# Optimization experiments

Hardware: AMD Instinct MI355X
Metric: run time of the kernel (lower is better)

The kernel has to match this reference:

```python
"""Hybrid causal decoder trunk, DEPTH layers over all SEQ positions.

Even layers: one combined input projection whose columns feed two parallel mixers,
  A = chunked causal gMLP spatial gating (4 channel groups x 128, chunks of 128 positions)
  B = RWKV-7 time mixing (8 heads x 64, data-dependent decay, vector-valued delta-rule state)
  outputs concatenated -> one output projection.
Odd layers: C = dilated sliding-window attention (16 heads x 64, NoPE), every head uses the
  three (window, dilation) patterns (128,1), (512,4), (2048,16) with keys gathered by stride,
  the three partial attentions combined weighted by their softmax denominators.
Every layer: pre-RMSNorm mixer + residual, then pre-RMSNorm gated FFN with causal depthwise
conv (width 3) between up-projection and activation + residual. Final RMSNorm.
Input x: (BATCH, SEQ, D_MODEL) float32. Output: (BATCH, SEQ, D_MODEL).
"""
import jax, jax.numpy as jnp
from jax import lax
import numpy as np

D_MODEL = 1024
BATCH = 1
SEQ = 16384
DEPTH = 2

N_EVEN = (DEPTH + 1) // 2
N_ODD = DEPTH // 2

A_WIDTH = D_MODEL // 2
A_GROUP = 128
A_GROUPS = A_WIDTH // A_GROUP
A_CHUNK = 128
LN_EPS = 1e-5
B_WIDTH = D_MODEL // 2
B_HEAD = 64
B_HEADS = B_WIDTH // B_HEAD
LORA_W = 64
LORA_A = 64
LORA_G = 128
GN_EPS = 64e-5
SHIFT_W = 3 * B_WIDTH + LORA_W + LORA_A + LORA_G
EVEN_IN = 2 * A_WIDTH + SHIFT_W
C_HEAD = 64
C_HEADS = D_MODEL // C_HEAD
C_PATTERNS = ((128, 1), (512, 4), (2048, 16))
Q_BLOCK = 128
NEG_INF = -1e30
D_FF = 2816
CONV_WIDTH = 3
RMS_EPS = 1e-6


def rmsnorm(x, g):
    xf = x.astype(jnp.float32)
    y = xf * lax.rsqrt(jnp.mean(xf * xf, axis=-1, keepdims=True) + RMS_EPS)
    return (y * g.astype(jnp.float32)).astype(x.dtype)


def shift_prev(h):
    return jnp.pad(h, ((0, 0), (1, 0), (0, 0)))[:, :-1]


def chunked_spatial_gating(u, v, ln_g, ln_b, w_s, b_s):
    bsz, t_len, _ = v.shape
    vf = v.astype(jnp.float32)
    mean = jnp.mean(vf, axis=-1, keepdims=True)
    var = jnp.mean(jnp.square(vf - mean), axis=-1, keepdims=True)
    vn = (vf - mean) * lax.rsqrt(var + LN_EPS) * ln_g.astype(jnp.float32) + ln_b.astype(jnp.float32)
    vc = vn.reshape(bsz, t_len // A_CHUNK, A_CHUNK, A_GROUPS, A_GROUP)
    causal = jnp.tril(jnp.ones((A_CHUNK, A_CHUNK), jnp.float32))
    mixed = jnp.einsum('gts,bnsgc->bntgc', w_s.astype(jnp.float32) * causal, vc)
    mixed = mixed + b_s.astype(jnp.float32).T[None, None, :, :, None]
    return u * mixed.reshape(bsz, t_len, A_WIDTH).astype(u.dtype)


def rwkv7_time_mix(p, mu, w0, w2, a0, a2, g2, k_k, k_a, r_k, gn_g, gn_b):
    bsz, t_len, _ = p.shape
    p = p + (shift_prev(p) - p) * mu
    cuts = np.cumsum([B_WIDTH, B_WIDTH, B_WIDTH, LORA_W, LORA_A])
    r, k, v, lw, la, lg = jnp.split(p, [int(c) for c in cuts], axis=-1)
    w = -jax.nn.softplus(-(w0 + jnp.tanh(lw) @ w2)) - 0.5
    decay = jnp.exp(-jnp.exp(w.astype(jnp.float32)))
    a = jax.nn.sigmoid(a0 + la @ a2)
    g = jax.nn.sigmoid(lg) @ g2

    def heads(z):
        return z.reshape(bsz, t_len, B_HEADS, B_HEAD).astype(jnp.float32)

    kk = heads(k * k_k)
    kk = kk * lax.rsqrt(jnp.maximum(jnp.sum(kk * kk, -1, keepdims=True), 1e-24))
    k = k * (1.0 + (a - 1.0) * k_a)
    rh, kh, vh, ah, wh = heads(r), heads(k), heads(v), heads(a), decay.reshape(bsz, t_len, B_HEADS, B_HEAD)

    def step(S, inp):
        r_t, w_t, k_t, v_t, kk_t, a_t = inp
        sa = jnp.einsum('bhvk,bhk->bhv', S, -kk_t)
        S = (S * w_t[:, :, None, :] + sa[..., None] * (kk_t * a_t)[:, :, None, :]
             + v_t[..., None] * k_t[:, :, None, :])
        return S, jnp.einsum('bhvk,bhk->bhv', S, r_t)

    tm = lambda z: jnp.swapaxes(z, 0, 1)
    S0 = jnp.zeros((bsz, B_HEADS, B_HEAD, B_HEAD), jnp.float32)
    _, o = lax.scan(step, S0, (tm(rh), tm(wh), tm(kh), tm(vh), tm(kk), tm(ah)))
    o = tm(o)
    mean = jnp.mean(o, -1, keepdims=True)
    var = jnp.mean(jnp.square(o - mean), -1, keepdims=True)
    o = ((o - mean) * lax.rsqrt(var + GN_EPS) * gn_g.reshape(B_HEADS, B_HEAD).astype(jnp.float32)
         + gn_b.reshape(B_HEADS, B_HEAD).astype(jnp.float32))
    bonus = jnp.sum(rh * kh * r_k.astype(jnp.float32), -1, keepdims=True) * vh
    out = (o + bonus).reshape(bsz, t_len, B_WIDTH).astype(p.dtype)
    return out * g


def dilated_attention(q, k, v):
    bsz, t_len = q.shape[:2]
    qf = q.astype(jnp.float32) * (C_HEAD ** -0.5)
    kf = k.astype(jnp.float32)
    vf = v.astype(jnp.float32)

    def block(t0):
        qb = lax.dynamic_slice_in_dim(qf, t0, Q_BLOCK, axis=1)
        i = t0 + jnp.arange(Q_BLOCK)
        outs, lses = [], []
        for window, dil in C_PATTERNS:
            j = jnp.arange(window // dil + 1)
            pos = i[:, None] - dil * j[None, :]
            valid = pos >= 0
            idx = jnp.maximum(pos, 0)
            kg = jnp.take(kf, idx, axis=1)
            vg = jnp.take(vf, idx, axis=1)
            s = jnp.einsum('bihd,bijhd->bhij', qb, kg)
            s = jnp.where(valid[None, None], s, NEG_INF)
            lse = jax.nn.logsumexp(s, axis=-1)
            pr = jnp.exp(s - lse[..., None])
            outs.append(jnp.einsum('bhij,bijhd->bihd', pr, vg))
            lses.append(lse)
        wts = jax.nn.softmax(jnp.stack(lses), axis=0)
        wts = jnp.transpose(wts, (0, 1, 3, 2))[..., None]
        return jnp.sum(wts * jnp.stack(outs), axis=0)

    starts = jnp.arange(t_len // Q_BLOCK) * Q_BLOCK
    ob = lax.map(block, starts)
    out = jnp.swapaxes(ob, 0, 1).reshape(bsz, t_len, C_HEADS * C_HEAD)
    return out.astype(q.dtype)


def conv_glu_ffn(h, w_up, conv_w, conv_b, w_down):
    z = h @ w_up
    z1 = shift_prev(z)
    z2 = shift_prev(z1)
    z = conv_w[0] * z2 + conv_w[1] * z1 + conv_w[2] * z + conv_b
    gate, val = jnp.split(z, 2, axis=-1)
    return (jax.nn.silu(gate) * val) @ w_down


def setup_inputs(seed: int = 0) -> dict:
    key = jax.random.key(seed)
    cnt = [0]

    def nk():
        cnt[0] += 1
        return jax.random.fold_in(key, cnt[0])

    def nrm(shape, scale):
        return scale * jax.random.normal(nk(), shape, jnp.float32)

    def gain(shape):
        return 1.0 + 0.02 * jax.random.normal(nk(), shape, jnp.float32)

    def unif(shape, lo, hi):
        return jax.random.uniform(nk(), shape, jnp.float32, lo, hi)

    D, E, O = D_MODEL, N_EVEN, N_ODD
    return {
        "x": nrm((BATCH, SEQ, D), 1.0),
        "ev_norm": gain((E, D)),
        "ev_w_in": nrm((E, D, EVEN_IN), D ** -0.5),
        "ev_ln_g": gain((E, A_WIDTH)),
        "ev_ln_b": nrm((E, A_WIDTH), 0.02),
        "ev_w_s": nrm((E, A_GROUPS, A_CHUNK, A_CHUNK), A_CHUNK ** -0.5),
        "ev_b_s": gain((E, A_GROUPS, A_CHUNK)),
        "ev_mu": unif((E, SHIFT_W), 0.0, 1.0),
        "ev_w0": unif((E, B_WIDTH), -6.5, -1.5),
        "ev_w2": nrm((E, LORA_W, B_WIDTH), 0.5 * LORA_W ** -0.5),
        "ev_a0": nrm((E, B_WIDTH), 0.1),
        "ev_a2": nrm((E, LORA_A, B_WIDTH), 0.5 * LORA_A ** -0.5),
        "ev_g2": nrm((E, LORA_G, B_WIDTH), LORA_G ** -0.5),
        "ev_k_k": 0.85 + nrm((E, B_WIDTH), 0.02),
        "ev_k_a": gain((E, B_WIDTH)),
        "ev_r_k": nrm((E, B_HEADS, B_HEAD), 0.1),
        "ev_gn_g": gain((E, B_WIDTH)),
        "ev_gn_b": nrm((E, B_WIDTH), 0.02),
        "ev_w_out": nrm((E, D, D), D ** -0.5),
        "od_norm": gain((O, D)),
        "od_w_qkv": nrm((O, D, 3 * D), D ** -0.5),
        "od_w_out": nrm((O, D, D), D ** -0.5),
        "ff_norm": gain((DEPTH, D)),
        "ff_w_up": nrm((DEPTH, D, 2 * D_FF), D ** -0.5),
        "ff_conv_w": nrm((DEPTH, CONV_WIDTH, 2 * D_FF), CONV_WIDTH ** -0.5),
        "ff_conv_b": nrm((DEPTH, 2 * D_FF), 0.02),
        "ff_w_down": nrm((DEPTH, D_FF, D), D_FF ** -0.5),
        "final_norm": gain((D,)),
    }


def reference(x, ev_norm, ev_w_in, ev_ln_g, ev_ln_b, ev_w_s, ev_b_s, ev_mu, ev_w0, ev_w2,
              ev_a0, ev_a2, ev_g2, ev_k_k, ev_k_a, ev_r_k, ev_gn_g, ev_gn_b, ev_w_out,
              od_norm, od_w_qkv, od_w_out, ff_norm, ff_w_up, ff_conv_w, ff_conv_b, ff_w_down,
              final_norm):
    bsz, t_len, _ = x.shape
    for layer in range(DEPTH):
        j = layer // 2
        if layer % 2 == 0:
            h = rmsnorm(x, ev_norm[j])
            p = h @ ev_w_in[j]
            y_a = chunked_spatial_gating(p[..., :A_WIDTH], p[..., A_WIDTH:2 * A_WIDTH],
                                         ev_ln_g[j], ev_ln_b[j], ev_w_s[j], ev_b_s[j])
            y_b = rwkv7_time_mix(p[..., 2 * A_WIDTH:], ev_mu[j], ev_w0[j], ev_w2[j], ev_a0[j],
                                 ev_a2[j], ev_g2[j], ev_k_k[j], ev_k_a[j], ev_r_k[j],
                                 ev_gn_g[j], ev_gn_b[j])
            x = x + jnp.concatenate([y_a, y_b], axis=-1) @ ev_w_out[j]
        else:
            h = rmsnorm(x, od_norm[j])
            qkv = (h @ od_w_qkv[j]).reshape(bsz, t_len, 3, C_HEADS, C_HEAD)
            y = dilated_attention(qkv[:, :, 0], qkv[:, :, 1], qkv[:, :, 2])
            x = x + y @ od_w_out[j]
        x = x + conv_glu_ffn(rmsnorm(x, ff_norm[layer]), ff_w_up[layer], ff_conv_w[layer],
                             ff_conv_b[layer], ff_w_down[layer])
    return rmsnorm(x, final_norm)
```

## Files before the change

kernel.hip:

```cpp
#include <hip/hip_runtime.h>
#include <hip/hip_cooperative_groups.h>
#include <cstdio>
#include <cstdint>
namespace cg = cooperative_groups;
namespace pg8 {
#define PG8_LAS __attribute__((address_space(3)))
typedef unsigned short bf16_t;
typedef short bf16x8 __attribute__((ext_vector_type(8)));
typedef float f32x4 __attribute__((ext_vector_type(4)));
typedef unsigned u32x4 __attribute__((ext_vector_type(4)));
constexpr int BM = 256, BK = 64, HALF = 128, HTB = HALF * BK * 2  , STAGE_BYTES = 8 * HTB, NXCD = 8, WGM = 8;

__host__ __device__ __forceinline__ int lds_byte(int r, int c) { const int st = (r >> 4) * 2 + (c >> 5), rr = r & 15, cc = c & 31, ob = rr * 64 + cc * 2; return st * 1024 + (ob ^ (((ob >> 9) & 1) << 5)); }
__host__ __device__ __forceinline__ void stage_rc(int b, int& R, int& C) { const int st = b / 1024, sb = b % 1024, swz = sb ^ (((sb >> 9) & 1) << 5); R = (st >> 1) * 16 + swz / 64; C = (st & 1) * 32 + (swz % 64) / 2; }
__host__ __device__ __forceinline__ int perm32(int rho) { const int n = rho >> 4, i = rho & 15; return 8 * (i >> 2) + 4 * n + (i & 3); }

struct Unit { int pm, pn; };
struct Gemm { const bf16_t* A; const bf16_t* Bt; int M, N, K; long tA, hA, tB, hB; int remapA; };

struct StaticOrder {
    int nM, nN, nwg, G, c;
    __host__ __device__ void init(int M, int N, int G_, int c_) { nM = M / BM; nN = N / BM; nwg = nM * nN; G = G_; c = c_; }
    __host__ __device__ void init2(int nM_, int nN_, int G_, int c_) { nM = nM_; nN = nN_; nwg = nM * nN; G = G_; c = c_; }
    __host__ __device__ bool next(int i, Unit& u) const {
// ... 603 lines not shown
    AttnFrags fa, fb;
    attn_load<DIL>(fa, Kb, VTc, cp, ns, kA, r, q4);
    attn_load<DIL>(fb, Kb, VTc, cp, ns + 32, kA, r, q4);
    attn_group(fa, ns, nlo, nhi, q4, qf, o, lrun);
    attn_load<DIL>(fa, Kb, VTc, cp, ns + 64, kA, r, q4);
    attn_group(fb, ns + 32, nlo, nhi, q4, qf, o, lrun);
    attn_load<DIL>(fb, Kb, VTc, cp, ns + 96, kA, r, q4);
    attn_group(fa, ns + 64, nlo, nhi, q4, qf, o, lrun);
    attn_load<DIL>(fa, Kb, VTc, cp, ns + 128, kA, r, q4);
    attn_group(fb, ns + 96, nlo, nhi, q4, qf, o, lrun);
    attn_group(fa, ns + 128, nlo, nhi, q4, qf, o, lrun);
    lrun += __shfl_xor(lrun, 16); lrun += __shfl_xor(lrun, 32);
    LAS float* orow = OACC + qloc * 68 + 4 * q4;
#pragma unroll
    for (int dt = 0; dt < 4; ++dt) {
        if (FIRST) *(LAS f32x4*)(orow + 16 * dt) = o[dt];
        else { const f32x4 prev = *(const LAS f32x4*)(orow + 16 * dt); *(LAS f32x4*)(orow + 16 * dt) = prev + o[dt]; }
    }
    if (q4 == 0) { if (FIRST) LACC[qloc] = lrun; else LACC[qloc] += lrun; }
}
__device__ __forceinline__ void attn_item(LAS unsigned char* lds, int item, int tid, int wave, int lane, const bf16* QKV, const bf16* VT1, const bf16* VT4, const bf16* VT16, bf16* AO) {
    const int h = item >> 6, blk = item & 63;
    LAS float* OACC = (LAS float*)lds;
    LAS float* LACC = (LAS float*)(lds + 256 * 68 * 4);
#pragma unroll 1
    for (int a = 0; a < 2; ++a) { const int ti = 2 * wave + a; attn_tile<1, true>(OACC, LACC, QKV, VT1, h, blk, 0, 256 * blk + 16 * ti, 16 * ti, 1, lane); }
    __syncthreads();
#pragma unroll 1
    for (int a = 0; a < 2; ++a) { const int ti = 2 * wave + a, c4 = ti >> 2, jj = ti & 3; attn_tile<4, false>(OACC, LACC, QKV, VT4, h, blk, c4, 64 * blk + 16 * jj, c4 + 64 * jj, 4, lane); }
    __syncthreads();
#pragma unroll 1
    for (int a = 0; a < 2; ++a) { const int ti = 2 * wave + a; attn_tile<16, false>(OACC, LACC, QKV, VT16, h, blk, ti, 16 * blk, ti, 16, lane); }
    __syncthreads();
#pragma unroll
    for (int i = 0; i < 4; ++i) {
        const int idx = tid + 512 * i, q = idx >> 3, j = idx & 7;
        const float inv = 1.0f / LACC[q];
        const f32x4 a0 = *(const LAS f32x4*)(OACC + q * 68 + 8 * j), a1 = *(const LAS f32x4*)(OACC + q * 68 + 8 * j + 4);
        v4u w; w.x = pk2(a0[0] * inv, a0[1] * inv); w.y = pk2(a0[2] * inv, a0[3] * inv); w.z = pk2(a1[0] * inv, a1[1] * inv); w.w = pk2(a1[2] * inv, a1[3] * inv);
        *(v4u*)(AO + (size_t)(256 * blk + q) * D + h * 64 + 8 * j) = w;
    }
    __syncthreads();
}
constexpr int CH_CL = 0, CH_AT = 17408, CH_RT = CH_AT + 9216, CH_BT = CH_RT + 9216, CH_KT = CH_BT + 9216, CH_BHT = CH_KT + 9216, CH_KHT = CH_BHT + 9216, CH_VT = CH_KHT + 9216,
              CH_MABF = CH_VT + 9216, CH_MAK = CH_MABF + 17408, CH_MBR = CH_MAK + 9216, CH_MKR = CH_MBR + 9216, CH_GL = CH_MKR + 9216, CH_MABB = CH_GL + 256, CH_TJ = CH_MABB + 9216, CH_END = CH_TJ + 2048;
static_assert(CH_END <= 147456, "chunk LDS map");
__device__ __forceinline__ void unpack8(const v4u raw, float (&v)[8]) {
    v[0] = __uint_as_float(raw.x << 16); v[1] = __uint_as_float(raw.x & 0xffff0000u); v[2] = __uint_as_float(raw.y << 16); v[3] = __uint_as_float(raw.y & 0xffff0000u);
    v[4] = __uint_as_float(raw.z << 16); v[5] = __uint_as_float(raw.z & 0xffff0000u); v[6] = __uint_as_float(raw.w << 16); v[7] = __uint_as_float(raw.w & 0xffff0000u);
}
__device__ __forceinline__ v4u pack8(const float (&v)[8]) { v4u o; o.x = pk2(v[0], v[1]); o.y = pk2(v[2], v[3]); o.z = pk2(v[4], v[5]); o.w = pk2(v[6], v[7]); return o; }

__device__ __forceinline__ void rwkv_chunk_block(LAS unsigned char* lds, int c, int tid, int wave, int lane, const bf16* P, const RwkvW& W, bf16* VV, bf16* GG, float* BS,
                                                 bf16* PMT, float* SLOC, bf16* QT, float* OLT, bf16* XLG) {
    const int t0 = c * 64;
    bf16* Xg = XLG + (size_t)c * 64 * 256;
    LAS float* CL = (LAS float*)(lds + CH_CL); LAS float* Y5F = (LAS float*)(lds + CH_CL);
    LAS bf16* AT = (LAS bf16*)(lds + CH_AT); LAS bf16* RT = (LAS bf16*)(lds + CH_RT); LAS bf16* BT = (LAS bf16*)(lds + CH_BT); LAS bf16* KT = (LAS bf16*)(lds + CH_KT);
    LAS bf16* UB = BT; LAS bf16* WB = KT;
    LAS bf16* BHT = (LAS bf16*)(lds + CH_BHT); LAS bf16* KHT = (LAS bf16*)(lds + CH_KHT); LAS bf16* VT = (LAS bf16*)(lds + CH_VT);
    LAS float* MABF = (LAS float*)(lds + CH_MABF); LAS bf16* MAK = (LAS bf16*)(lds + CH_MAK); LAS bf16* MBR = (LAS bf16*)(lds + CH_MBR); LAS bf16* MKR = (LAS bf16*)(lds + CH_MKR);
    LAS float* GL = (LAS float*)(lds + CH_GL); LAS bf16* MABB = (LAS bf16*)(lds + CH_MABB); LAS bf16* TJB = (LAS bf16*)(lds + CH_TJ);
    LAS float* LDv = (LAS float*)(lds + CH_AT);
    LAS float* SSP = (LAS float*)(lds + CH_TJ);
    const int r = lane & 15, q4 = lane >> 4, par = wave & 1;
    {
        v4u cur[4], prv[4];
#pragma unroll
        for (int i = 0; i < 4; ++i) {
            const int idx = tid + 512 * i, t = idx >> 5, j8 = (idx & 31) * 8;
            const bf16* p = P + (size_t)(t0 + t) * EIN + 1024 + 1536 + j8;
            cur[i] = *(const v4u*)p;
            if (t0 + t > 0) prv[i] = *(const v4u*)(p - EIN); else { prv[i].x = 0u; prv[i].y = 0u; prv[i].z = 0u; prv[i].w = 0u; }
        }
#pragma unroll
        for (int i = 0; i < 4; ++i) {
            const int idx = tid + 512 * i, t = idx >> 5, j8 = (idx & 31) * 8;
            float cv[8], pv[8], ov[8];
            unpack8(cur[i], cv); unpack8(prv[i], pv);
            const f32x4 m0 = *(const f32x4*)(W.mu + 1536 + j8), m1 = *(const f32x4*)(W.mu + 1536 + j8 + 4);
            const float mu8[8] = {m0.x, m0.y, m0.z, m0.w, m1.x, m1.y, m1.z, m1.w};
#pragma unroll
            for (int e = 0; e < 8; ++e) {
                const float ps = cv[e] + (pv[e] - cv[e]) * mu8[e];
                ov[e] = j8 < 64 ? (1.0f - 2.0f / (1.0f + __expf(2.0f * ps))) : (j8 < 128 ? ps : 1.0f / (1.0f + __expf(-ps)));
            }
            *(v4u*)(Xg + t * 256 + j8) = pack8(ov);
        }
    }
    __threadfence();
    __syncthreads();
    const int tt = wave >> 1;
#pragma unroll 1
    for (int h = 0; h < 8; ++h) {
    const int item = c * 8 + h;
    int tid_o = tid; asm volatile("" : "+v"(tid_o));
    const int tid = tid_o, lane = tid & 63, wave = __builtin_amdgcn_readfirstlane(tid >> 6), r = lane & 15, q4 = lane >> 4, par = wave & 1, tt = wave >> 1;
    (void)lane;
    float kr_[2][4]; unsigned apk[2][2], kpk[2][2], rpk[2][2], vpk[2][2];
    {
        f32x4 aW[2], aA[2], aG[2];
#pragma unroll
        for (int ci = 0; ci < 2; ++ci) { aW[ci] = (f32x4){0.f, 0.f, 0.f, 0.f}; aA[ci] = aW[ci]; aG[ci] = aW[ci]; }
#pragma unroll
        for (int ks = 0; ks < 2; ++ks) {
            const bf16x8 xw = *(const bf16x8*)(Xg + (16 * tt + r) * 256 + ks * 32 + q4 * 8), xa = *(const bf16x8*)(Xg + (16 * tt + r) * 256 + 64 + ks * 32 + q4 * 8);
#pragma unroll
// ... 191 lines not shown
            f32x4 x = (f32x4){0.f, 0.f, 0.f, 0.f};
            x = MFMA16(__builtin_bit_cast(bf16x8, ft), __builtin_bit_cast(bf16x8, fh), x);
            x = MFMA16(__builtin_bit_cast(bf16x8, ft), __builtin_bit_cast(bf16x8, fl), x);
            xb[J][0] = pk2(x[0], x[1]); xb[J][1] = pk2(x[2], x[3]);
            LAS bf16* Xo = (wave < 4) ? (UB + (16 * wave + r) * 72) : (WB + (16 * (wave - 4) + r) * 72);
            v2u w; w.x = xb[J][0]; w.y = xb[J][1];
            *(LAS v2u*)(Xo + 16 * J + 4 * q4) = w;
        }
    }
    __syncthreads();
    {
        const int kind = wave >> 1;
        const LAS bf16* X1; const LAS bf16* Y1; const LAS bf16* X2 = nullptr; const LAS bf16* Y2 = nullptr;
        if (kind == 0) { X1 = UB; Y1 = MBR; X2 = VT; Y2 = MKR; }
        else if (kind == 1) { X1 = BHT; Y1 = UB; X2 = KHT; Y2 = VT; }
        else if (kind == 2) { X1 = WB; Y1 = MBR; }
        else { X1 = WB; Y1 = BHT; }
        f32x4 acc[2][4];
#pragma unroll
        for (int a = 0; a < 2; ++a)
#pragma unroll
            for (int b = 0; b < 4; ++b) acc[a][b] = (f32x4){0.f, 0.f, 0.f, 0.f};
#pragma unroll
        for (int ks = 0; ks < 2; ++ks) {
            bf16x8 xf[2], yf[4];
#pragma unroll
            for (int a = 0; a < 2; ++a) xf[a] = *(const LAS bf16x8*)(X1 + (16 * (2 * par + a) + r) * 72 + ks * 32 + q4 * 8);
#pragma unroll
            for (int b = 0; b < 4; ++b) yf[b] = *(const LAS bf16x8*)(Y1 + (16 * b + r) * 72 + ks * 32 + q4 * 8);
#pragma unroll
            for (int a = 0; a < 2; ++a)
#pragma unroll
                for (int b = 0; b < 4; ++b) acc[a][b] = MFMA16(xf[a], yf[b], acc[a][b]);
        }
        if (kind < 2) {
#pragma unroll
            for (int ks = 0; ks < 2; ++ks) {
                bf16x8 xf[2], yf[4];
#pragma unroll
                for (int a = 0; a < 2; ++a) xf[a] = *(const LAS bf16x8*)(X2 + (16 * (2 * par + a) + r) * 72 + ks * 32 + q4 * 8);
#pragma unroll
                for (int b = 0; b < 4; ++b) yf[b] = *(const LAS bf16x8*)(Y2 + (16 * b + r) * 72 + ks * 32 + q4 * 8);
#pragma unroll
                for (int a = 0; a < 2; ++a)
#pragma unroll
                    for (int b = 0; b < 4; ++b) acc[a][b] = MFMA16(xf[a], yf[b], acc[a][b]);
            }
        }
#pragma unroll
        for (int a = 0; a < 2; ++a)
#pragma unroll
            for (int b = 0; b < 4; ++b) {
                const int i0 = 16 * (2 * par + a) + 4 * q4, j = 16 * b + r;
                if (kind == 0) *(f32x4*)(OLT + ((size_t)item * 64 + j) * 64 + i0) = acc[a][b];
                else if (kind == 1) *(f32x4*)(SLOC + ((size_t)item * 64 + j) * 64 + i0) = acc[a][b];
                else if (kind == 2) {
                    const v2u rw = *(const LAS v2u*)(RT + j * 72 + i0);
                    v2u w; w.x = pk2(acc[a][b][0] + __uint_as_float(rw.x << 16), acc[a][b][1] + __uint_as_float(rw.x & 0xffff0000u));
                    w.y = pk2(acc[a][b][2] + __uint_as_float(rw.y << 16), acc[a][b][3] + __uint_as_float(rw.y & 0xffff0000u));
                    *(v2u*)(QT + ((size_t)item * 64 + j) * 64 + i0) = w;
                } else {
                    f32x4 m = acc[a][b];
#pragma unroll
                    for (int e = 0; e < 4; ++e) if (i0 + e == j) m[e] += GL[j];
                    v2u w; w.x = pk2(m[0], m[1]); w.y = pk2(m[2], m[3]);
                    *(v2u*)(PMT + ((size_t)item * 64 + j) * 64 + i0) = w;
                }
            }
    }
    __syncthreads();
    }
}

struct ScanOps { bf16x8 pf[4][2]; f32x4 sl[4]; };
__device__ __forceinline__ void scan_ops_load(ScanOps& o, int it, int v, int r, int q4, const bf16* PMT, const float* SLOC) {
#pragma unroll
    for (int kt = 0; kt < 4; ++kt) {
        o.sl[kt] = *(const f32x4*)(SLOC + ((size_t)it * 64 + v) * 64 + 16 * kt + 4 * q4);
#pragma unroll
        for (int ks = 0; ks < 2; ++ks) {
            const bf16* p = PMT + ((size_t)it * 64 + 16 * kt + r) * 64 + 32 * ks + 4 * q4;
            const v2u lo = *(const v2u*)p, hi = *(const v2u*)(p + 16);
            v4u w; w.x = lo.x; w.y = lo.y; w.z = hi.x; w.w = hi.y;
            o.pf[kt][ks] = __builtin_bit_cast(bf16x8, w);
        }
    }
}
constexpr int SCAN_NS = 8, SCAN_SLOT = 12288, SCAN_FLAGS = SCAN_NS * SCAN_SLOT;
__device__ __forceinline__ void scan_slot_write(const ScanOps& o, LAS unsigned char* slot, int lane) {
    LAS v4u* p = (LAS v4u*)slot;
#pragma unroll
    for (int kt = 0; kt < 4; ++kt) {
        p[(2 * kt) * 64 + lane] = __builtin_bit_cast(v4u, o.pf[kt][0]); p[(2 * kt + 1) * 64 + lane] = __builtin_bit_cast(v4u, o.pf[kt][1]);
        p[(8 + kt) * 64 + lane] = __builtin_bit_cast(v4u, o.sl[kt]);
    }
}
__device__ __forceinline__ void rwkv_state_scan_wg(LAS unsigned char* lds, int hv, int tid, int wave, int lane, const bf16* PMT, const float* SLOC, bf16* SC) {
    const int h = hv >> 2, vt = hv & 3, r = lane & 15, q4 = lane >> 4, v = 16 * vt + r;
    constexpr int NC = M / 64;
    volatile LAS int* ready = (volatile LAS int*)(lds + SCAN_FLAGS);
    volatile LAS int* consumed = (volatile LAS int*)(lds + SCAN_FLAGS + 64);
    if (tid < 32) ((LAS int*)(lds + SCAN_FLAGS))[tid] = 0;
    __syncthreads();
    if (wave == 0) {
        unsigned hw[4][2], lw[4][2];
#pragma unroll
        for (int kt = 0; kt < 4; ++kt) { hw[kt][0] = 0u; hw[kt][1] = 0u; lw[kt][0] = 0u; lw[kt][1] = 0u; }
        for (int c = 0; c < NC; ++c) {
            const int sl = c & (SCAN_NS - 1);
            while (ready[sl] != c + 1) { }
            asm volatile("" ::: "memory");
            const LAS v4u* p = (const LAS v4u*)(lds + sl * SCAN_SLOT);
            v4u pf[4][2], s4[4];
#pragma unroll
            for (int kt = 0; kt < 4; ++kt) { pf[kt][0] = p[(2 * kt) * 64 + lane]; pf[kt][1] = p[(2 * kt + 1) * 64 + lane]; s4[kt] = p[(8 + kt) * 64 + lane]; }
            asm volatile("s_waitcnt lgkmcnt(0)" ::: "memory");
            if (lane == 0) *consumed = c + 1;
            { bf16* sc = SC + ((size_t)(c * 8 + h) * 64 + v) * 64 + 4 * q4;
#pragma unroll
              for (int kt = 0; kt < 4; ++kt) { v2u w; w.x = hw[kt][0]; w.y = hw[kt][1]; *(v2u*)(sc + 16 * kt) = w; } }
            v4u a0, a1, b0, b1;
            a0.x = hw[0][0]; a0.y = hw[0][1]; a0.z = hw[1][0]; a0.w = hw[1][1]; a1.x = hw[2][0]; a1.y = hw[2][1]; a1.z = hw[3][0]; a1.w = hw[3][1];
            b0.x = lw[0][0]; b0.y = lw[0][1]; b0.z = lw[1][0]; b0.w = lw[1][1]; b1.x = lw[2][0]; b1.y = lw[2][1]; b1.z = lw[3][0]; b1.w = lw[3][1];
            const bf16x8 sh0 = __builtin_bit_cast(bf16x8, a0), sh1 = __builtin_bit_cast(bf16x8, a1), sl0 = __builtin_bit_cast(bf16x8, b0), sl1 = __builtin_bit_cast(bf16x8, b1);
#pragma unroll
            for (int kt = 0; kt < 4; ++kt) {
                f32x4 n = __builtin_bit_cast(f32x4, s4[kt]);
                const bf16x8 p0 = __builtin_bit_cast(bf16x8, pf[kt][0]), p1 = __builtin_bit_cast(bf16x8, pf[kt][1]);
                n = MFMA16(p0, sh0, n); n = MFMA16(p1, sh1, n); n = MFMA16(p0, sl0, n); n = MFMA16(p1, sl1, n);
                hw[kt][0] = pk2(n[0], n[1]); hw[kt][1] = pk2(n[2], n[3]);
                lw[kt][0] = pk2(n[0] - __uint_as_float(hw[kt][0] << 16), n[1] - __uint_as_float(hw[kt][0] & 0xffff0000u));
                lw[kt][1] = pk2(n[2] - __uint_as_float(hw[kt][1] << 16), n[3] - __uint_as_float(hw[kt][1] & 0xffff0000u));
            }
        }
    } else {
        const int j = wave - 1;
        ScanOps A, B, C;
        scan_ops_load(A, j * 8 + h, v, r, q4, PMT, SLOC);
        scan_ops_load(B, (j + 7) * 8 + h, v, r, q4, PMT, SLOC);
        scan_ops_load(C, (j + 14) * 8 + h, v, r, q4, PMT, SLOC);
#define SCAN_PUBLISH(BUF, cc) do { const int c_ = (cc); if (c_ < NC) { \
            while (*consumed < c_ - (SCAN_NS - 1)) __builtin_amdgcn_s_sleep(8);     \
            asm volatile("" ::: "memory"); \
            scan_slot_write(BUF, lds + (c_ & (SCAN_NS - 1)) * SCAN_SLOT, lane); \
            asm volatile("s_waitcnt lgkmcnt(0)" ::: "memory"); \
            if (lane == 0) ready[c_ & (SCAN_NS - 1)] = c_ + 1; \
            if (c_ + 21 < NC) scan_ops_load(BUF, (c_ + 21) * 8 + h, v, r, q4, PMT, SLOC); } } while (0)
        for (int c = j; c < NC; c += 21) { SCAN_PUBLISH(A, c); SCAN_PUBLISH(B, c + 7); SCAN_PUBLISH(C, c + 14); }
#undef SCAN_PUBLISH
    }
    __syncthreads();
}
__device__ __forceinline__ void rwkv_chunk_out(int item, int lane, const bf16* SC, const bf16* QT, const float* OLT, const float* BS, const bf16* VV, const bf16* GG,
                                               const float* gn_g, const float* gn_b, bf16* Y) {
    const int c = item >> 3, h = item & 7, r = lane & 15, q4 = lane >> 4;
    bf16x8 sf[4][2];
#pragma unroll
    for (int vt = 0; vt < 4; ++vt)
#pragma unroll
        for (int ks = 0; ks < 2; ++ks) sf[vt][ks] = *(const bf16x8*)(SC + ((size_t)item * 64 + 16 * vt + r) * 64 + 32 * ks + 8 * q4);
    f32x4 gg4[4], gb4[4];
#pragma unroll
    for (int vt = 0; vt < 4; ++vt) { gg4[vt] = *(const f32x4*)(gn_g + h * 64 + 16 * vt + 4 * q4); gb4[vt] = *(const f32x4*)(gn_b + h * 64 + 16 * vt + 4 * q4); }
    for (int tt = 0; tt < 4; ++tt) {
        const int tl = 16 * tt + r, t = c * 64 + tl;
        bf16x8 qf[2];
#pragma unroll
        for (int ks = 0; ks < 2; ++ks) qf[ks] = *(const bf16x8*)(QT + ((size_t)item * 64 + tl) * 64 + 32 * ks + 8 * q4);
        f32x4 o[4]; float s = 0.f;
#pragma unroll
        for (int vt = 0; vt < 4; ++vt) {
            o[vt] = *(const f32x4*)(OLT + ((size_t)item * 64 + tl) * 64 + 16 * vt + 4 * q4);
            o[vt] = MFMA16(sf[vt][0], qf[0], o[vt]); o[vt] = MFMA16(sf[vt][1], qf[1], o[vt]);
            s += (o[vt][0] + o[vt][1]) + (o[vt][2] + o[vt][3]);
        }
        s += __shfl_xor(s, 16); s += __shfl_xor(s, 32);
        const float mean = s * (1.f / 64.f);
        float qv = 0.f;
#pragma unroll
        for (int vt = 0; vt < 4; ++vt) { o[vt] = o[vt] - mean; qv += (o[vt][0] * o[vt][0] + o[vt][1] * o[vt][1]) + (o[vt][2] * o[vt][2] + o[vt][3] * o[vt][3]); }
        qv += __shfl_xor(qv, 16); qv += __shfl_xor(qv, 32);
        const float rstd = 1.0f / sqrtf(qv * (1.f / 64.f) + 64e-5f);
        const float bon = BS[(size_t)t * 8 + h];
#pragma unroll
        for (int vt = 0; vt < 4; ++vt) {
            const size_t oo = (size_t)t * BW + h * 64 + 16 * vt + 4 * q4;
            const v2u vr = *(const v2u*)(VV + oo), gr = *(const v2u*)(GG + oo);
            const float v0 = __uint_as_float(vr.x << 16), v1 = __uint_as_float(vr.x & 0xffff0000u), v2 = __uint_as_float(vr.y << 16), v3 = __uint_as_float(vr.y & 0xffff0000u);
            const float g0 = __uint_as_float(gr.x << 16), g1 = __uint_as_float(gr.x & 0xffff0000u), g2 = __uint_as_float(gr.y << 16), g3 = __uint_as_float(gr.y & 0xffff0000u);
            const f32x4 y = o[vt] * rstd * gg4[vt] + gb4[vt];
            v2u w; w.x = pk2((y[0] + bon * v0) * g0, (y[1] + bon * v1) * g1); w.y = pk2((y[2] + bon * v2) * g2, (y[3] + bon * v3) * g3);
            *(v2u*)(Y + (size_t)t * D + 512 + h * 64 + 16 * vt + 4 * q4) = w;
        }
    }
}
#define XB_TMO      128
#define XB_XCNT(j)  (256  + 64 * (j))
#define XB_XSUB(j)  (1280 + 64 * (j))
#define XB_XGEN(j)  (2304 + 64 * (j))
#define XB_TOP      3328
#define XB_TOPGEN   3392
#define XCD_BAR_WORDS 3456
#define XB_SPIN_CAP (1u << 18)

__device__ __forceinline__ unsigned xb_ld(unsigned* p)              { return __hip_atomic_load(p, __ATOMIC_RELAXED, __HIP_MEMORY_SCOPE_AGENT); }
__device__ __forceinline__ unsigned xb_add(unsigned* p, unsigned v) { return __hip_atomic_fetch_add(p, v, __ATOMIC_RELAXED, __HIP_MEMORY_SCOPE_AGENT); }
__device__ __forceinline__ unsigned xb_xcc_id() { return (unsigned)__builtin_amdgcn_s_getreg((3 << 11) | 20) & 0xFu; }
#define XB_SPIN(cond, bar) do { unsigned _sp = 0; while (cond) { __builtin_amdgcn_s_sleep(1); \
    if ((++_sp & 255u) == 0u) { if (xb_ld(&(bar)[XB_TMO])) break; if (_sp > XB_SPIN_CAP) { atomicAdd(&(bar)[XB_TMO], 1u); break; } } } } while (0)

struct XcdBarrier {
    unsigned* bar; unsigned x;
    volatile LAS unsigned* st;
};

__device__ __forceinline__ XcdBarrier xcd_barrier_post(unsigned* bar, volatile LAS unsigned* st) {
    XcdBarrier b; b.bar = bar; b.x = xb_xcc_id(); b.st = st;
    if (threadIdx.x == 0) (void)xb_add(&bar[XB_XCNT(b.x)], 1u);
    return b;
}
__device__ __forceinline__ void xcd_barrier_complete(unsigned* bar, unsigned x, unsigned& nloc, unsigned& nx) {
    const unsigned G = gridDim.x * gridDim.y * gridDim.z;
    unsigned sum, cnt, mine, sp = 0u;
    for (;;) {
        sum = 0u; cnt = 0u; mine = 0u;
#pragma unroll
        for (unsigned j = 0; j < 16; ++j) { const unsigned c = xb_ld(&bar[XB_XCNT(j)]); sum += c; cnt += (c > 0u) ? 1u : 0u; mine = (j == x) ? c : mine; }
        if (sum == G) break;
        __builtin_amdgcn_s_sleep(1);
        if ((++sp & 255u) == 0u) { if (xb_ld(&bar[XB_TMO])) break; if (sp > XB_SPIN_CAP) { atomicAdd(&bar[XB_TMO], 1u); break; } }
    }
    nloc = mine > 0u ? mine : 1u; nx = cnt > 0u ? cnt : 1u;
}

__device__ __forceinline__ void xcd_barrier(const XcdBarrier& b) {
    asm volatile("s_waitcnt vmcnt(0)" ::: "memory");
    __syncthreads();
    if (threadIdx.x == 0) {
        unsigned* bar = b.bar;
        __builtin_amdgcn_s_waitcnt(0);
        unsigned nloc = b.st[0], nx = b.st[1];
        if (nloc == 0u) { xcd_barrier_complete(bar, b.x, nloc, nx); b.st[0] = nloc; b.st[1] = nx; }
        const unsigned old = xb_add(&bar[XB_XSUB(b.x)], 1u);
        const unsigned gen = old / nloc;
        if (old + 1u == (gen + 1u) * nloc) {
            __builtin_amdgcn_fence(__ATOMIC_RELEASE, "agent");
            asm volatile("s_waitcnt vmcnt(0)" ::: "memory");
            const unsigned og = xb_add(&bar[XB_TOP], 1u);
            const unsigned tg = og / nx;
            if (og + 1u == (tg + 1u) * nx) xb_add(&bar[XB_TOPGEN], 1u);
            else XB_SPIN(xb_ld(&bar[XB_TOPGEN]) == tg, bar);
            __builtin_amdgcn_fence(__ATOMIC_ACQUIRE, "agent");
            xb_add(&bar[XB_XGEN(b.x)], 1u);
            asm volatile("s_waitcnt vmcnt(0)" ::: "memory");
        } else {
            XB_SPIN(xb_ld(&bar[XB_XGEN(b.x)]) == gen, bar);
            __builtin_amdgcn_fence(__ATOMIC_ACQUIRE, "agent");
            asm volatile("s_waitcnt vmcnt(0)" ::: "memory");
        }
    }
    __syncthreads();
}
struct Args { const float* in[28]; float* out; unsigned char* ws; };
#define GRID_SYNC() do { XcdBarrier b_; b_.bar = (unsigned*)args.ws; b_.x = xb_xcc_id(); b_.st = (volatile LAS unsigned*)(lds + LDS_BYTES - 64); xcd_barrier(b_); } while (0)
#define PHASE_VARS int tid = threadIdx.x; asm volatile("" : "+v"(tid)); const int lane = tid & 63; const int wave = __builtin_amdgcn_readfirstlane(tid >> 6); \
    int G = gridDim.x; asm volatile("" : "+s"(G)); int bx = blockIdx.x; asm volatile("" : "+s"(bx)); const int gw = bx * NWAVES + wave, NGW = G * NWAVES; (void)lane; (void)gw; (void)NGW; (void)tid
#define WSP(T, off) ((T*)(args.ws + (off)))
#define XIN (args.in[0])
#define OUTF (args.out)
#define WA WSP(bf16, WS_WA)
#define WB WSP(bf16, WS_WB)
#define XN WSP(bf16, WS_XN)
#define P WSP(bf16, WS_P)
#define LD WSP(float, WS_LD)
#define KK WSP(bf16, WS_KK)
#define BB WSP(bf16, WS_BB)
#define KP WSP(bf16, WS_KP)
#define RR WSP(bf16, WS_RR)
#define VV WSP(bf16, WS_VV)
#define GG ((bf16*)args.out)
#define SCB ((bf16*)((unsigned char*)args.out + 16 * MiB))
#define OLT ((float*)((unsigned char*)args.out + 32 * MiB))
#define PMT WSP(bf16, WS_LD)
#define SLOC WSP(float, WS_LD + 16 * MiB)
#define QTB WSP(bf16, WS_LD + 48 * MiB)
#define BS WSP(float, WS_BS)
#define W2T WSP(bf16, WS_W2T)
#define A2T WSP(bf16, WS_A2T)
#define G2T WSP(bf16, WS_G2T)
#define YC WSP(bf16, WS_XN)
#define ACT WSP(bf16, WS_GEN)
#define QKV WSP(bf16, WS_QKV)
#define VT1 WSP(bf16, WS_VT1)
#define VT4 WSP(bf16, WS_VT4)
#define VT16 WSP(bf16, WS_VT16)
__global__ void __launch_bounds__(NWAVES * 64, 2) hybrid_fwd(Args args) {
    extern __shared__ __attribute__((aligned(16))) unsigned char lds_raw[];
    LAS unsigned char* lds = (LAS unsigned char*)lds_raw;
    if (threadIdx.x < 16) ((LAS unsigned*)(lds + LDS_BYTES - 64))[threadIdx.x] = 0u;
    __syncthreads();
    (void)xcd_barrier_post((unsigned*)args.ws, (volatile LAS unsigned*)(lds + LDS_BYTES - 64));

    { PHASE_VARS;
    {
        LAS float* scr = (LAS float*)(lds + wave * 16384);
        const int IL = 16 + 16 + 32;
        for (int it = gw; it < IL; it += NGW) {
            if (it < 16) transpose_item(args.in[9], 64, 512, W2T, scr, it, lane);
            else if (it < 32) transpose_item(args.in[11], 64, 512, A2T, scr, it - 16, lane);
            else transpose_item(args.in[12], 128, 512, G2T, scr, it - 32, lane);
        }
        norm_phase(lds, gw, NGW, wave, lane, XIN, args.in[1], XN, args.in[2], D, EIN, WA, args.in[18], D, D, WB);
    }

    }
    cg::this_grid().sync();
    { PHASE_VARS;

    {
        pg8::Gemm g{XN, WA, M, EIN, D, 256L * D * 2, 128L * D * 2, 256L * D * 2, 128L * D * 2, 0}; pg8::StaticOrder S; S.init(M, EIN, G, bx);
        pg8::EpiBf16<0> E{P, EIN, nullptr, 0, 0, 1.f};
        pg8::gemm_phase<pg8::EpiBf16<0>, pg8::StaticOrder, true, true>(lds, g, S, E);
    }

    }
    GRID_SYNC();
    { PHASE_VARS;
        RwkvW W{args.in[7], args.in[8], args.in[10], args.in[13], args.in[14], args.in[15], W2T, A2T, G2T};
        for (int ck = bx; ck < M / 64; ck += G) rwkv_chunk_block(lds, ck, tid, wave, lane, P, W, VV, GG, BS, PMT, SLOC, QTB, OLT, WSP(bf16, WS_WA));
    }
    GRID_SYNC();
    { PHASE_VARS;
        if (bx < 32) rwkv_state_scan_wg(lds, bx, tid, wave, lane, PMT, SLOC, SCB);
        else for (int it = bx - 32; it < (M / 128) * 4; it += G - 32) gmlp_item(lds, it, tid, wave, lane, P, args.in[3], args.in[4], args.in[5], args.in[6], YC);
    }
    GRID_SYNC();
    { PHASE_VARS;
        for (int it = gw; it < (M / 64) * 8; it += NGW) rwkv_chunk_out(it, lane, SCB, QTB, OLT, BS, VV, GG, args.in[16], args.in[17], YC);
    }
    GRID_SYNC();
    { PHASE_VARS;

    {
        pg8::Gemm g{YC, WB, M, D, D, 256L * D * 2, 128L * D * 2, 256L * D * 2, 128L * D * 2, 0}; pg8::StaticOrder S; S.init(M, D, G, bx);
        pg8::EpiRes E{XIN, OUTF, D};
        pg8::gemm_phase<pg8::EpiRes, pg8::StaticOrder, true, true>(lds, g, S, E);
    }

    }
    GRID_SYNC();
    { PHASE_VARS;
        norm_phase(lds, gw, NGW, wave, lane, OUTF, args.in[22] + 0 * D, XN, args.in[23] + (size_t)0 * D * FF2, D, FF2, WA, args.in[26] + (size_t)0 * FF * D, FF, D, WB);
    }
    GRID_SYNC();
    { PHASE_VARS;
        pg8::Gemm g{XN - 2 * D, WA, M, FF2, D, 248L * D * 2, 124L * D * 2, 128L * D * 2, 2816L * D * 2, 1}; pg8::StaticOrder S; S.init2(67, 22, G, bx);
        pg8::EpiConvGlu E{ACT, args.in[24] + (size_t)0 * 3 * FF2, args.in[25] + (size_t)0 * FF2, M};
        pg8::gemm_phase<pg8::EpiConvGlu, pg8::StaticOrder, true, true>(lds, g, S, E);
    }
    GRID_SYNC();
    { PHASE_VARS;
        pg8::Gemm g{ACT, WB, M, D, FF, 256L * FF * 2, 128L * FF * 2, 256L * FF * 2, 128L * FF * 2, 0}; pg8::StaticOrder S; S.init(M, D, G, bx);
        pg8::EpiRes E{OUTF, OUTF, D};
        pg8::gemm_phase<pg8::EpiRes, pg8::StaticOrder, true, true>(lds, g, S, E);
    }
    GRID_SYNC();
    { PHASE_VARS;
        norm_phase(lds, gw, NGW, wave, lane, OUTF, args.in[19], XN, args.in[20], D, NQKV, WA, args.in[21], D, D, WB);
    }
    GRID_SYNC();
    { PHASE_VARS;
        pg8::Gemm g{XN, WA, M, NQKV, D, 256L * D * 2, 128L * D * 2, 256L * D * 2, 128L * D * 2, 0}; pg8::StaticOrder S; S.init(M, NQKV, G, bx);
        pg8::EpiBf16<0> E{QKV, NQKV, nullptr, 0, 0, 1.f};
        pg8::gemm_phase<pg8::EpiBf16<0>, pg8::StaticOrder, true, true>(lds, g, S, E);
    }
    GRID_SYNC();
    { PHASE_VARS;
        for (int it = bx; it < 16 * 64; it += G) vtrans_item(lds, it, tid, QKV, VT1, VT4, VT16);
    }
    GRID_SYNC();
    { PHASE_VARS;
        for (int it = bx; it < 16 * 64; it += G) attn_item(lds, it, tid, wave, lane, QKV, VT1, VT4, VT16, YC);
    }
    GRID_SYNC();
    { PHASE_VARS;
        pg8::Gemm g{YC, WB, M, D, D, 256L * D * 2, 128L * D * 2, 256L * D * 2, 128L * D * 2, 0}; pg8::StaticOrder S; S.init(M, D, G, bx);
        pg8::EpiRes E{OUTF, OUTF, D};
        pg8::gemm_phase<pg8::EpiRes, pg8::StaticOrder, true, true>(lds, g, S, E);
    }
    GRID_SYNC();
    { PHASE_VARS;
        norm_phase(lds, gw, NGW, wave, lane, OUTF, args.in[22] + 1 * D, XN, args.in[23] + (size_t)1 * D * FF2, D, FF2, WA, args.in[26] + (size_t)1 * FF * D, FF, D, WB);
    }
    GRID_SYNC();
    { PHASE_VARS;
        pg8::Gemm g{XN - 2 * D, WA, M, FF2, D, 248L * D * 2, 124L * D * 2, 128L * D * 2, 2816L * D * 2, 1}; pg8::StaticOrder S; S.init2(67, 22, G, bx);
        pg8::EpiConvGlu E{ACT, args.in[24] + (size_t)1 * 3 * FF2, args.in[25] + (size_t)1 * FF2, M};
        pg8::gemm_phase<pg8::EpiConvGlu, pg8::StaticOrder, true, true>(lds, g, S, E);
    }
    GRID_SYNC();
    { PHASE_VARS;
        pg8::Gemm g{ACT, WB, M, D, FF, 256L * FF * 2, 128L * FF * 2, 256L * FF * 2, 128L * FF * 2, 0}; pg8::StaticOrder S; S.init(M, D, G, bx);
        pg8::EpiRes E{OUTF, OUTF, D};
        pg8::gemm_phase<pg8::EpiRes, pg8::StaticOrder, true, true>(lds, g, S, E);
    }
    GRID_SYNC();
    { PHASE_VARS;
        for (int m = gw; m < M; m += NGW) rms_row_inplace(OUTF + (size_t)m * D, args.in[27], lane);
    }
}

#undef WSP
#undef XIN
#undef OUTF
#undef WA
#undef WB
#undef XN
#undef P
#undef LD
#undef KK
#undef BB
#undef KP
#undef RR
#undef VV
#undef GG
#undef SCB
#undef OLT
#undef PMT
#undef SLOC
#undef QTB
#undef BS
#undef W2T
#undef A2T
#undef G2T
#undef YC
#undef ACT
#undef QKV
#undef VT1
#undef VT4
#undef VT16
extern "C" void kernel_launch(void* const* d_in, const int* in_sizes, int n_in, void* d_out, int out_size, void* d_ws, size_t ws_size, hipStream_t stream) {
    static int grid = 0;
    if (grid == 0) {
        if (n_in != 28 || in_sizes[0] != M * D || out_size != M * D || ws_size < WS_END) { fprintf(stderr, "kernel_launch: unexpected shapes (n_in %d, in0 %d, out %d, ws %zu)\n", n_in, n_in > 0 ? in_sizes[0] : -1, out_size, ws_size); grid = -1; return; }
        int dev = 0, cus = 0, per_cu = 0;
        if (hipGetDevice(&dev) != hipSuccess || hipDeviceGetAttribute(&cus, hipDeviceAttributeMultiprocessorCount, dev) != hipSuccess) { grid = -1; return; }
        if (hipFuncSetAttribute((const void*)hybrid_fwd, hipFuncAttributeMaxDynamicSharedMemorySize, LDS_BYTES) != hipSuccess) { fprintf(stderr, "kernel_launch: hipFuncSetAttribute failed\n"); grid = -1; return; }
        if (hipOccupancyMaxActiveBlocksPerMultiprocessor(&per_cu, (const void*)hybrid_fwd, NWAVES * 64, LDS_BYTES) != hipSuccess || per_cu < 1) { fprintf(stderr, "kernel_launch: occupancy query says %d\n", per_cu); per_cu = 1; }
        (void)hipGetLastError();
        grid = cus;
    }
    if (grid < 0) return;
    if (hipMemsetAsync(d_ws, 0, 65536, stream) != hipSuccess) { fprintf(stderr, "kernel_launch: hipMemsetAsync failed\n"); return; }
    Args a{};
    for (int i = 0; i < 28; ++i) a.in[i] = (const float*)d_in[i];
    a.out = (float*)d_out; a.ws = (unsigned char*)d_ws;
    void* kargs[] = {&a};
    hipError_t e = hipLaunchCooperativeKernel((const void*)hybrid_fwd, dim3(grid), dim3(NWAVES * 64), kargs, LDS_BYTES, stream);
    if (e != hipSuccess) fprintf(stderr, "kernel_launch: cooperative launch failed: %s (grid %d)\n", hipGetErrorString(e), grid);
}
```

Measured before the change: 1.723 ms.

## Split RWKV state scan into two halves with transition-matrix correction

The sequential RWKV state scan over all 256 chunks is split into two independent 128-chunk halves. A third task per head/value-tile scans the second half's transition products from an identity start. The output phase then corrects second-half states by applying the first half's final state through the accumulated transitions. This halves the serial scan length and triples the number of scan workgroups, at the cost of extra MFMA work and extra bf16 buffers in chunk_out, and fewer workgroups left for the gMLP items. The intra-chunk output buffer is also stored as bf16 instead of fp32, which cuts its traffic but loses precision.

```diff
diff --git a/kernel.hip b/kernel.hip
--- a/kernel.hip
+++ b/kernel.hip
@@ -679,7 +679,7 @@
 __device__ __forceinline__ v4u pack8(const float (&v)[8]) { v4u o; o.x = pk2(v[0], v[1]); o.y = pk2(v[2], v[3]); o.z = pk2(v[4], v[5]); o.w = pk2(v[6], v[7]); return o; }
 
 __device__ __forceinline__ void rwkv_chunk_block(LAS unsigned char* lds, int c, int tid, int wave, int lane, const bf16* P, const RwkvW& W, bf16* VV, bf16* GG, float* BS,
-                                                 bf16* PMT, float* SLOC, bf16* QT, float* OLT, bf16* XLG) {
+                                                 bf16* PMT, float* SLOC, bf16* QT, bf16* OLT, bf16* XLG) {
     const int t0 = c * 64;
     bf16* Xg = XLG + (size_t)c * 64 * 256;
     LAS float* CL = (LAS float*)(lds + CH_CL); LAS float* Y5F = (LAS float*)(lds + CH_CL);
@@ -977,7 +977,7 @@
 #pragma unroll
             for (int b = 0; b < 4; ++b) {
                 const int i0 = 16 * (2 * par + a) + 4 * q4, j = 16 * b + r;
-                if (kind == 0) *(f32x4*)(OLT + ((size_t)item * 64 + j) * 64 + i0) = acc[a][b];
+                if (kind == 0) { v2u w; w.x = pk2(acc[a][b][0], acc[a][b][1]); w.y = pk2(acc[a][b][2], acc[a][b][3]); *(v2u*)(OLT + ((size_t)item * 64 + j) * 64 + i0) = w; }
                 else if (kind == 1) *(f32x4*)(SLOC + ((size_t)item * 64 + j) * 64 + i0) = acc[a][b];
                 else if (kind == 2) {
                     const v2u rw = *(const LAS v2u*)(RT + j * 72 + i0);
@@ -1020,9 +1020,11 @@
         p[(8 + kt) * 64 + lane] = __builtin_bit_cast(v4u, o.sl[kt]);
     }
 }
-__device__ __forceinline__ void rwkv_state_scan_wg(LAS unsigned char* lds, int hv, int tid, int wave, int lane, const bf16* PMT, const float* SLOC, bf16* SC) {
-    const int h = hv >> 2, vt = hv & 3, r = lane & 15, q4 = lane >> 4, v = 16 * vt + r;
-    constexpr int NC = M / 64;
+__device__ __forceinline__ void rwkv_state_scan_wg(LAS unsigned char* lds, int task, int tid, int wave, int lane, const bf16* PMT, const float* SLOC, bf16* SC, bf16* TC, bf16* SG) {
+    const int h = task / 12, sub = task % 12, mode = sub >= 8 ? 1 : 0, vt = sub & 3, c0 = sub >= 4 ? 128 : 0;
+    const int r = lane & 15, q4 = lane >> 4, v = 16 * vt + r;
+    constexpr int NC = 128;
+    bf16* OUT = mode ? TC : SC;
     volatile LAS int* ready = (volatile LAS int*)(lds + SCAN_FLAGS);
     volatile LAS int* consumed = (volatile LAS int*)(lds + SCAN_FLAGS + 64);
     if (tid < 32) ((LAS int*)(lds + SCAN_FLAGS))[tid] = 0;
@@ -1030,18 +1032,24 @@
     if (wave == 0) {
         unsigned hw[4][2], lw[4][2];
 #pragma unroll
-        for (int kt = 0; kt < 4; ++kt) { hw[kt][0] = 0u; hw[kt][1] = 0u; lw[kt][0] = 0u; lw[kt][1] = 0u; }
-        for (int c = 0; c < NC; ++c) {
-            const int sl = c & (SCAN_NS - 1);
-            while (ready[sl] != c + 1) { }
+        for (int kt = 0; kt < 4; ++kt) {
+#pragma unroll
+            for (int w = 0; w < 2; ++w) {
+                lw[kt][w] = 0u;
+                hw[kt][w] = (mode == 1 && kt == vt) ? ((4 * q4 + 2 * w == r ? 0x3F80u : 0u) | (4 * q4 + 2 * w + 1 == r ? 0x3F800000u : 0u)) : 0u;
+            }
+        }
+        for (int lc = 0; lc < NC; ++lc) {
+            const int sl = lc & (SCAN_NS - 1), c = c0 + lc;
+            while (ready[sl] != lc + 1) { }
             asm volatile("" ::: "memory");
             const LAS v4u* p = (const LAS v4u*)(lds + sl * SCAN_SLOT);
             v4u pf[4][2], s4[4];
 #pragma unroll
             for (int kt = 0; kt < 4; ++kt) { pf[kt][0] = p[(2 * kt) * 64 + lane]; pf[kt][1] = p[(2 * kt + 1) * 64 + lane]; s4[kt] = p[(8 + kt) * 64 + lane]; }
             asm volatile("s_waitcnt lgkmcnt(0)" ::: "memory");
-            if (lane == 0) *consumed = c + 1;
-            { bf16* sc = SC + ((size_t)(c * 8 + h) * 64 + v) * 64 + 4 * q4;
+            if (lane == 0) *consumed = lc + 1;
+            { bf16* sc = OUT + ((size_t)(c * 8 + h) * 64 + v) * 64 + 4 * q4;
 #pragma unroll
               for (int kt = 0; kt < 4; ++kt) { v2u w; w.x = hw[kt][0]; w.y = hw[kt][1]; *(v2u*)(sc + 16 * kt) = w; } }
             v4u a0, a1, b0, b1;
@@ -1058,25 +1066,30 @@
                 lw[kt][1] = pk2(n[2] - __uint_as_float(hw[kt][1] << 16), n[3] - __uint_as_float(hw[kt][1] & 0xffff0000u));
             }
         }
+        if (sub < 4) {
+            bf16* sg = SG + ((size_t)h * 64 + v) * 64 + 4 * q4;
+#pragma unroll
+            for (int kt = 0; kt < 4; ++kt) { v2u w; w.x = hw[kt][0]; w.y = hw[kt][1]; *(v2u*)(sg + 16 * kt) = w; }
+        }
     } else {
         const int j = wave - 1;
         ScanOps A, B, C;
-        scan_ops_load(A, j * 8 + h, v, r, q4, PMT, SLOC);
-        scan_ops_load(B, (j + 7) * 8 + h, v, r, q4, PMT, SLOC);
-        scan_ops_load(C, (j + 14) * 8 + h, v, r, q4, PMT, SLOC);
+#define SCAN_LOAD(BUF, lc_) do { scan_ops_load(BUF, (c0 + (lc_)) * 8 + h, v, r, q4, PMT, SLOC); if (mode) { _Pragma("unroll") for (int kt_ = 0; kt_ < 4; ++kt_) BUF.sl[kt_] = (f32x4){0.f, 0.f, 0.f, 0.f}; } } while (0)
+        SCAN_LOAD(A, j); SCAN_LOAD(B, j + 7); SCAN_LOAD(C, j + 14);
 #define SCAN_PUBLISH(BUF, cc) do { const int c_ = (cc); if (c_ < NC) { \
             while (*consumed < c_ - (SCAN_NS - 1)) __builtin_amdgcn_s_sleep(8);     \
             asm volatile("" ::: "memory"); \
             scan_slot_write(BUF, lds + (c_ & (SCAN_NS - 1)) * SCAN_SLOT, lane); \
             asm volatile("s_waitcnt lgkmcnt(0)" ::: "memory"); \
             if (lane == 0) ready[c_ & (SCAN_NS - 1)] = c_ + 1; \
-            if (c_ + 21 < NC) scan_ops_load(BUF, (c_ + 21) * 8 + h, v, r, q4, PMT, SLOC); } } while (0)
+            if (c_ + 21 < NC) SCAN_LOAD(BUF, c_ + 21); } } while (0)
         for (int c = j; c < NC; c += 21) { SCAN_PUBLISH(A, c); SCAN_PUBLISH(B, c + 7); SCAN_PUBLISH(C, c + 14); }
 #undef SCAN_PUBLISH
-    }
-    __syncthreads();
-}
-__device__ __forceinline__ void rwkv_chunk_out(int item, int lane, const bf16* SC, const bf16* QT, const float* OLT, const float* BS, const bf16* VV, const bf16* GG,
+#undef SCAN_LOAD
+    }
+    __syncthreads();
+}
+__device__ __forceinline__ void rwkv_chunk_out(int item, int lane, const bf16* SC, const bf16* QT, const bf16* OLT, const bf16* TC, const bf16* SG, const float* BS, const bf16* VV, const bf16* GG,
                                                const float* gn_g, const float* gn_b, bf16* Y) {
     const int c = item >> 3, h = item & 7, r = lane & 15, q4 = lane >> 4;
     bf16x8 sf[4][2];
@@ -1084,6 +1097,19 @@
     for (int vt = 0; vt < 4; ++vt)
 #pragma unroll
         for (int ks = 0; ks < 2; ++ks) sf[vt][ks] = *(const bf16x8*)(SC + ((size_t)item * 64 + 16 * vt + r) * 64 + 32 * ks + 8 * q4);
+    const bool corr = c >= 128;
+    bf16x8 tcf[4][2], sgf[4][2];
+    if (corr) {
+#pragma unroll
+        for (int kt = 0; kt < 4; ++kt)
+#pragma unroll
+            for (int ks = 0; ks < 2; ++ks) {
+                tcf[kt][ks] = *(const bf16x8*)(TC + ((size_t)item * 64 + 16 * kt + r) * 64 + 32 * ks + 8 * q4);
+                const bf16* p = SG + ((size_t)h * 64 + 16 * kt + r) * 64 + 32 * ks + 4 * q4;
+                const v2u lo = *(const v2u*)p, hi = *(const v2u*)(p + 16);
+                v4u w; w.x = lo.x; w.y = lo.y; w.z = hi.x; w.w = hi.y; sgf[kt][ks] = __builtin_bit_cast(bf16x8, w);
+            }
+    }
     f32x4 gg4[4], gb4[4];
 #pragma unroll
     for (int vt = 0; vt < 4; ++vt) { gg4[vt] = *(const f32x4*)(gn_g + h * 64 + 16 * vt + 4 * q4); gb4[vt] = *(const f32x4*)(gn_b + h * 64 + 16 * vt + 4 * q4); }
@@ -1095,10 +1121,23 @@
         f32x4 o[4]; float s = 0.f;
 #pragma unroll
         for (int vt = 0; vt < 4; ++vt) {
-            o[vt] = *(const f32x4*)(OLT + ((size_t)item * 64 + tl) * 64 + 16 * vt + 4 * q4);
+            { const v2u ow = *(const v2u*)(OLT + ((size_t)item * 64 + tl) * 64 + 16 * vt + 4 * q4);
+              o[vt] = (f32x4){__uint_as_float(ow.x << 16), __uint_as_float(ow.x & 0xffff0000u), __uint_as_float(ow.y << 16), __uint_as_float(ow.y & 0xffff0000u)}; }
             o[vt] = MFMA16(sf[vt][0], qf[0], o[vt]); o[vt] = MFMA16(sf[vt][1], qf[1], o[vt]);
-            s += (o[vt][0] + o[vt][1]) + (o[vt][2] + o[vt][3]);
-        }
+        }
+        if (corr) {
+            f32x4 z[4];
+#pragma unroll
+            for (int kt = 0; kt < 4; ++kt) { z[kt] = (f32x4){0.f, 0.f, 0.f, 0.f}; z[kt] = MFMA16(tcf[kt][0], qf[0], z[kt]); z[kt] = MFMA16(tcf[kt][1], qf[1], z[kt]); }
+            bf16x8 zs[2];
+#pragma unroll
+            for (int ks = 0; ks < 2; ++ks) { v4u w; w.x = pk2(z[2 * ks][0], z[2 * ks][1]); w.y = pk2(z[2 * ks][2], z[2 * ks][3]); w.z = pk2(z[2 * ks + 1][0], z[2 * ks + 1][1]); w.w = pk2(z[2 * ks + 1][2], z[2 * ks + 1][3]);
+                zs[ks] = __builtin_bit_cast(bf16x8, w); }
+#pragma unroll
+            for (int vt = 0; vt < 4; ++vt) { o[vt] = MFMA16(sgf[vt][0], zs[0], o[vt]); o[vt] = MFMA16(sgf[vt][1], zs[1], o[vt]); }
+        }
+#pragma unroll
+        for (int vt = 0; vt < 4; ++vt) s += (o[vt][0] + o[vt][1]) + (o[vt][2] + o[vt][3]);
         s += __shfl_xor(s, 16); s += __shfl_xor(s, 32);
         const float mean = s * (1.f / 64.f);
         float qv = 0.f;
@@ -1205,7 +1244,9 @@
 #define VV WSP(bf16, WS_VV)
 #define GG ((bf16*)args.out)
 #define SCB ((bf16*)((unsigned char*)args.out + 16 * MiB))
-#define OLT ((float*)((unsigned char*)args.out + 32 * MiB))
+#define OLT ((bf16*)((unsigned char*)args.out + 32 * MiB))
+#define TCB ((bf16*)((unsigned char*)args.out + 48 * MiB))
+#define SGB WSP(bf16, 512 * 1024)
 #define PMT WSP(bf16, WS_LD)
 #define SLOC WSP(float, WS_LD + 16 * MiB)
 #define QTB WSP(bf16, WS_LD + 48 * MiB)
@@ -1256,12 +1297,12 @@
     }
     GRID_SYNC();
     { PHASE_VARS;
-        if (bx < 32) rwkv_state_scan_wg(lds, bx, tid, wave, lane, PMT, SLOC, SCB);
-        else for (int it = bx - 32; it < (M / 128) * 4; it += G - 32) gmlp_item(lds, it, tid, wave, lane, P, args.in[3], args.in[4], args.in[5], args.in[6], YC);
-    }
-    GRID_SYNC();
-    { PHASE_VARS;
-        for (int it = gw; it < (M / 64) * 8; it += NGW) rwkv_chunk_out(it, lane, SCB, QTB, OLT, BS, VV, GG, args.in[16], args.in[17], YC);
+        if (bx < 96) rwkv_state_scan_wg(lds, bx, tid, wave, lane, PMT, SLOC, SCB, TCB, SGB);
+        else for (int it = bx - 96; it < (M / 128) * 4; it += G - 96) gmlp_item(lds, it, tid, wave, lane, P, args.in[3], args.in[4], args.in[5], args.in[6], YC);
+    }
+    GRID_SYNC();
+    { PHASE_VARS;
+        for (int it = gw; it < (M / 64) * 8; it += NGW) rwkv_chunk_out(it, lane, SCB, QTB, OLT, TCB, SGB, BS, VV, GG, args.in[16], args.in[17], YC);
     }
     GRID_SYNC();
     { PHASE_VARS;
@@ -1351,6 +1392,8 @@
 #undef GG
 #undef SCB
 #undef OLT
+#undef TCB
+#undef SGB
 #undef PMT
 #undef SLOC
 #undef QTB
```

New measurement: 1.670 ms. 3.1% less time.
